# Optimization experiments

Hardware: AMD Instinct MI355X
Metric: run time of the kernel (lower is better)

Reference implementation:

```python
import jax, jax.numpy as jnp
from jax import lax

D_MODEL = 1024
BATCH = 16
SEQ = 256
DEPTH = 2
DEC_BATCH = 2
DEC_SEQ = 2048

GRID_W = 64
N_EVEN = (DEPTH + 1) // 2
N_ODD = DEPTH // 2
N_DIR = 2
CONV_W = D_MODEL
CONV_TAPS = 3
WKV_W = D_MODEL
WKV_HEAD_DIM = 64
WKV_HEADS = WKV_W // WKV_HEAD_DIM
DECAY_RANK = 64
ICLR_RANK = 64
GN_EPS = 64e-5
GLA_HEADS = 4
GLA_DK_TOTAL = D_MODEL // 2
GLA_DV_TOTAL = D_MODEL
GLA_DK = GLA_DK_TOTAL // GLA_HEADS
GLA_DV = GLA_DV_TOTAL // GLA_HEADS
GLA_GATE_RANK = 16
GLA_GATE_NORM = 16.0
GLA_CHUNK = 64
EVEN_IN = 4 * CONV_W + 4 * WKV_W
ODD_IN = 2 * GLA_DK_TOTAL + 2 * GLA_DV_TOTAL
EVEN_SPLITS = [CONV_W, 2 * CONV_W, 3 * CONV_W, 4 * CONV_W, 4 * CONV_W + WKV_W, 4 * CONV_W + 2 * WKV_W, 4 * CONV_W + 3 * WKV_W]
ODD_SPLITS = [GLA_DK_TOTAL, 2 * GLA_DK_TOTAL, 2 * GLA_DK_TOTAL + GLA_DV_TOTAL]
NORM_EPS = 1e-6


def _rmsnorm(x, g):
    xf = x.astype(jnp.float32)
    y = xf * lax.rsqrt(jnp.mean(xf * xf, axis=-1, keepdims=True) + NORM_EPS)
    return (y * g.astype(jnp.float32)).astype(x.dtype)


def _short_conv(u, w, row_len):
    b, t, ch = u.shape
    ug = u.reshape(b, t // row_len, row_len, ch)
    up = jnp.pad(ug, ((0, 0), (0, 0), (1, 1), (0, 0)))
    y = w[0] * up[:, :, :-2] + w[1] * up[:, :, 1:-1] + w[2] * up[:, :, 2:]
    return y.reshape(b, t, ch)


def _orient(xf, xb):
    return jnp.stack([xf, jnp.flip(xb, axis=1)], axis=0)


def _unorient(o):
    return o[0] + jnp.flip(o[1], axis=1)


def _wkv7_scan(r, w, k, kk, a, v, s0):
    def step(s, inp):
        r_t, w_t, k_t, kk_t, a_t, v_t = inp
        s_kk = jnp.einsum('zbhvk,zbhk->zbhv', s, kk_t)
        s = (s * w_t[..., None, :] - s_kk[..., :, None] * (kk_t * a_t)[..., None, :]
             + v_t[..., :, None] * k_t[..., None, :])
        return s, jnp.einsum('zbhvk,zbhk->zbhv', s, r_t)
    xs = tuple(jnp.moveaxis(z, 2, 0) for z in (r, w, k, kk, a, v))
    s_fin, o = lax.scan(step, s0, xs)
    return jnp.moveaxis(o, 0, 2), s_fin


def _gla_chunk_scan(q, k, v, g, s0):
    z, b, t, h, _ = q.shape
    n = t // GLA_CHUNK

    def chunks(x):
        return x.reshape(z, b, n, GLA_CHUNK, h, x.shape[-1]).transpose(2, 0, 1, 4, 3, 5)

    mask = jnp.tril(jnp.ones((GLA_CHUNK, GLA_CHUNK), dtype=bool))

    def step(s, inp):
        q_c, k_c, v_c, g_c = inp
        bc = jnp.cumsum(g_c, axis=-2)
        b_last = bc[..., -1:, :]
        qe = q_c * jnp.exp(bc)
        ke = k_c * jnp.exp(-bc)
        att = jnp.where(mask, jnp.einsum('zbhid,zbhjd->zbhij', qe, ke), 0.0)
        o = jnp.einsum('zbhij,zbhje->zbhie', att, v_c) + jnp.einsum('zbhid,zbhde->zbhie', qe, s)
        s = (jnp.exp(b_last)[..., 0, :, None] * s
             + jnp.einsum('zbhjd,zbhje->zbhde', k_c * jnp.exp(b_last - bc), v_c))
        return s, o

    s_fin, o = lax.scan(step, s0, (chunks(q), chunks(k), chunks(v), chunks(g)))
    o = o.transpose(1, 2, 0, 4, 3, 5).reshape(z, b, t, h, v.shape[-1])
    return o, s_fin


def _mixer_conv_wkv(h, s0, row_len, w_in, w_out, conv_w, w0, w1, w2, a0, a1, a2,
                    k_k, k_a, r_k, ln_w, ln_b):
    f32 = jnp.float32
    b, t, _ = h.shape
    heads = lambda z: z.reshape(z.shape[:-1] + (WKV_HEADS, WKV_HEAD_DIM))
    u, gb, gc, zc, r, k, v, zw = jnp.split(h @ w_in, EVEN_SPLITS, axis=-1)
    o_conv = jax.nn.silu(zc) * gb * _short_conv(gc * u, conv_w, row_len)
    hf = h.astype(f32)
    w_raw = w0[:, None, None, :] + jnp.einsum('zbtr,zrc->zbtc', jnp.tanh(jnp.einsum('btd,zdr->zbtr', hf, w1)), w2)
    decay = jnp.exp(-jnp.exp(-jax.nn.softplus(-w_raw) - 0.5))
    iclr = jax.nn.sigmoid(a0[:, None, None, :] + jnp.einsum('zbtr,zrc->zbtc', jnp.einsum('btd,zdr->zbtr', hf, a1), a2))
    rf, kf, vf = r.astype(f32), k.astype(f32), v.astype(f32)
    kk = heads(kf * k_k)
    kk = kk / jnp.maximum(jnp.sqrt(jnp.sum(kk * kk, axis=-1, keepdims=True)), 1e-12)
    k_mod = heads(kf[None] * (1.0 + (iclr - 1.0) * k_a))
    decay_h, iclr_h = heads(decay), heads(iclr)
    rh, vh = heads(rf), heads(vf)
    o, s_fin = _wkv7_scan(_orient(rh, rh), _orient(decay_h[0], decay_h[1]), _orient(k_mod[0], k_mod[1]),
                          _orient(kk, kk), _orient(iclr_h[0], iclr_h[1]), _orient(vh, vh), s0.astype(f32))
    o = _unorient(o)
    mu = jnp.mean(o, axis=-1, keepdims=True)
    var = jnp.mean(jnp.square(o - mu), axis=-1, keepdims=True)
    gn = ((o - mu) * lax.rsqrt(var + GN_EPS)).reshape(b, t, WKV_W) * ln_w + ln_b
    bonus = jnp.sum(rh[None] * k_mod * r_k, axis=(0, -1))[..., None] * vh
    o_wkv = (gn + bonus.reshape(b, t, WKV_W)) * jax.nn.silu(zw.astype(f32))
    y = jnp.concatenate([o_conv, o_wkv.astype(h.dtype)], axis=-1) @ w_out
    return y, s_fin


def _mixer_gla(h, s0, w_in, w_out, gk1, gk2, gk_b, g_norm):
    f32 = jnp.float32
    b, t, _ = h.shape
    kh = lambda z: z.reshape(z.shape[:-1] + (GLA_HEADS, GLA_DK))
    vhd = lambda z: z.reshape(z.shape[:-1] + (GLA_HEADS, GLA_DV))
    q, k, v, zg = jnp.split(h @ w_in, ODD_SPLITS, axis=-1)
    hf = h.astype(f32)
    g = jax.nn.log_sigmoid(jnp.einsum('zbtr,zrc->zbtc', jnp.einsum('btd,zdr->zbtr', hf, gk1), gk2)
                           + gk_b[:, None, None, :]) / GLA_GATE_NORM
    g = kh(g)
    qh = kh(q.astype(f32) * GLA_DK ** -0.5)
    khh = kh(k.astype(f32))
    vh = vhd(v.astype(f32))
    o, s_fin = _gla_chunk_scan(_orient(qh, qh), _orient(khh, khh), _orient(vh, vh),
                               _orient(g[0], g[1]), s0.astype(f32))
    o = _unorient(o)
    o = o * lax.rsqrt(jnp.mean(o * o, axis=-1, keepdims=True) + NORM_EPS) * g_norm
    o = o.reshape(b, t, GLA_DV_TOTAL) * jax.nn.silu(zg.astype(f32))
    return o.astype(h.dtype) @ w_out, s_fin


def _trunk(x, cvec, s_wkv, s_gla, row_len, norm_g, ada_w, ada_b, final_g, even, odd):
    f32 = jnp.float32
    new_wkv, new_gla = [], []
    cf = jax.nn.silu(cvec.astype(f32))
    for l in range(DEPTH):
        mod = cf @ ada_w[l].astype(f32) + ada_b[l].astype(f32)
        shift, scale, gate = jnp.split(mod[:, None, :], 3, axis=-1)
        h = (_rmsnorm(x, norm_g[l]).astype(f32) * (1.0 + scale) + shift).astype(x.dtype)
        i = l // 2
        if l % 2 == 0:
            y, s = _mixer_conv_wkv(h, jnp.swapaxes(s_wkv[:, i], 0, 1), row_len, *[p[i] for p in even])
            new_wkv.append(jnp.swapaxes(s, 0, 1))
        else:
            y, s = _mixer_gla(h, jnp.swapaxes(s_gla[:, i], 0, 1), *[p[i] for p in odd])
            new_gla.append(jnp.swapaxes(s, 0, 1))
        x = (x.astype(f32) + gate * y.astype(f32)).astype(x.dtype)
    return _rmsnorm(x, final_g), jnp.stack(new_wkv, axis=1), jnp.stack(new_gla, axis=1)


def setup_inputs(seed: int = 0) -> dict:
    key = jax.random.key(seed)
    ks = iter(jax.random.split(key, 40))
    f32 = jnp.float32
    nrm = lambda shape, s: jax.random.normal(next(ks), shape, f32) * s
    D = D_MODEL
    return {
        'x_prompt': nrm((BATCH, SEQ, D), 1.0),
        'x_sample': nrm((DEC_BATCH, DEC_SEQ, D), 1.0),
        'state_wkv': nrm((DEC_BATCH, N_EVEN, N_DIR, WKV_HEADS, WKV_HEAD_DIM, WKV_HEAD_DIM), 0.3),
        'state_gla': nrm((DEC_BATCH, N_ODD, N_DIR, GLA_HEADS, GLA_DK, GLA_DV), 0.3),
        'c': nrm((DEC_BATCH, D), 1.0),
        'c_ctx': nrm((D,), 1.0),
        'norm_g': 1.0 + nrm((DEPTH, D), 0.02),
        'ada_w': nrm((DEPTH, D, 3 * D), 0.5 * D ** -0.5),
        'ada_b': nrm((DEPTH, 3 * D), 0.01),
        'final_g': 1.0 + nrm((D,), 0.02),
        'e_w_in': nrm((N_EVEN, D, EVEN_IN), D ** -0.5),
        'e_w_out': nrm((N_EVEN, CONV_W + WKV_W, D), (CONV_W + WKV_W) ** -0.5),
        'conv_w': nrm((N_EVEN, CONV_TAPS, CONV_W), 0.5),
        'wkv_w0': jax.random.uniform(next(ks), (N_EVEN, N_DIR, WKV_W), f32, -6.0, 1.0),
        'wkv_w1': nrm((N_EVEN, N_DIR, D, DECAY_RANK), D ** -0.5),
        'wkv_w2': nrm((N_EVEN, N_DIR, DECAY_RANK, WKV_W), 0.1 * DECAY_RANK ** -0.5),
        'wkv_a0': nrm((N_EVEN, N_DIR, WKV_W), 0.5),
        'wkv_a1': nrm((N_EVEN, N_DIR, D, ICLR_RANK), D ** -0.5),
        'wkv_a2': nrm((N_EVEN, N_DIR, ICLR_RANK, WKV_W), 0.1 * ICLR_RANK ** -0.5),
        'wkv_k_k': 0.85 + nrm((N_EVEN, WKV_W), 0.1),
        'wkv_k_a': 1.0 + nrm((N_EVEN, WKV_W), 0.1),
        'wkv_r_k': nrm((N_EVEN, WKV_HEADS, WKV_HEAD_DIM), 0.1),
        'wkv_ln_w': 1.0 + nrm((N_EVEN, WKV_W), 0.02),
        'wkv_ln_b': nrm((N_EVEN, WKV_W), 0.01),
        'o_w_in': nrm((N_ODD, D, ODD_IN), D ** -0.5),
        'o_w_out': nrm((N_ODD, GLA_DV_TOTAL, D), GLA_DV_TOTAL ** -0.5),
        'gla_gk1': nrm((N_ODD, N_DIR, D, GLA_GATE_RANK), D ** -0.5),
        'gla_gk2': nrm((N_ODD, N_DIR, GLA_GATE_RANK, GLA_DK_TOTAL), GLA_GATE_RANK ** -0.5),
        'gla_gk_b': nrm((N_ODD, N_DIR, GLA_DK_TOTAL), 0.5),
        'gla_g_norm': 1.0 + nrm((N_ODD, GLA_DV), 0.02),
    }


def reference(x_prompt, x_sample, state_wkv, state_gla, c, c_ctx, norm_g, ada_w, ada_b, final_g,
              e_w_in, e_w_out, conv_w, wkv_w0, wkv_w1, wkv_w2, wkv_a0, wkv_a1, wkv_a2,
              wkv_k_k, wkv_k_a, wkv_r_k, wkv_ln_w, wkv_ln_b,
              o_w_in, o_w_out, gla_gk1, gla_gk2, gla_gk_b, gla_g_norm):
    even = (e_w_in, e_w_out, conv_w, wkv_w0, wkv_w1, wkv_w2, wkv_a0, wkv_a1, wkv_a2,
            wkv_k_k, wkv_k_a, wkv_r_k, wkv_ln_w, wkv_ln_b)
    odd = (o_w_in, o_w_out, gla_gk1, gla_gk2, gla_gk_b, gla_g_norm)
    n_ctx_req, ctx_len = x_prompt.shape[0], x_prompt.shape[1]
    zero_wkv = jnp.zeros((n_ctx_req,) + state_wkv.shape[1:], jnp.float32)
    zero_gla = jnp.zeros((n_ctx_req,) + state_gla.shape[1:], jnp.float32)
    y_prompt, new_state_wkv, new_state_gla = _trunk(x_prompt, c_ctx[None, :], zero_wkv, zero_gla, ctx_len,
                                                    norm_g, ada_w, ada_b, final_g, even, odd)
    y_sample, _, _ = _trunk(x_sample, c, state_wkv, state_gla, GRID_W,
                            norm_g, ada_w, ada_b, final_g, even, odd)
    return (y_prompt, y_sample, new_state_wkv, new_state_gla)
```

## Files before the change

### kernel.hip

```cpp
#include <hip/hip_runtime.h>
#include <hip/hip_cooperative_groups.h>
#include <cstdio>
namespace cg = cooperative_groups;

#define LAS __attribute__((address_space(3)))
typedef unsigned short bf16_t;
typedef short bf16x8 __attribute__((ext_vector_type(8)));
typedef float f32x4 __attribute__((ext_vector_type(4)));
typedef unsigned u32x4 __attribute__((ext_vector_type(4)));
typedef unsigned u32x2 __attribute__((ext_vector_type(2)));

#ifndef MULTI_LAUNCH
#define MULTI_LAUNCH 0
#endif

constexpr int D = 1024, NTOK = 8192, NPTOK = 4096;
constexpr int N0 = 8448;
constexpr int N1 = 3328;
constexpr int NTHR = 512;
constexpr int LDS_MAIN = 139264;
constexpr int LDS_BYTES = LDS_MAIN + 256;

constexpr size_t MB = 1024 * 1024;
constexpr size_t WS_CTL = 0;
// ... 108 lines not shown
#define PG8_SA(b, h) (((b) * 2 + (h)) * HTB)
#define PG8_SB(b, h) ((4 + (b) * 2 + (h)) * HTB)
#define PG8_STAGE(bufoff, gbase, voff) do { _Pragma("unroll") for (int _i = 0; _i < 2; ++_i) \
        __builtin_amdgcn_global_load_lds((const unsigned*)((const char*)(gbase) + (voff)[_i]), (LAS unsigned*)(lds + (bufoff) + ldsw + _i * 8192), 16, 0, 0); } while (0)
#define PG8_LDA(dst, b, h) do { _Pragma("unroll") for (int m = 0; m < 4; ++m) _Pragma("unroll") for (int k = 0; k < 2; ++k) dst[m][k] = *(const LAS bf16x8*)(lds + PG8_SA(b, h) + aoff + m * 2048 + k * 1024); } while (0)
#define PG8_LDB(dst, b, h) do { _Pragma("unroll") for (int n = 0; n < 2; ++n) _Pragma("unroll") for (int k = 0; k < 2; ++k) dst[n][k] = *(const LAS bf16x8*)(lds + PG8_SB(b, h) + boff + n * 2048 + k * 1024); } while (0)
#define PG8_MMA(ai, bj, At, Bt) do { __builtin_amdgcn_s_setprio(1); _Pragma("unroll") for (int m = 0; m < 4; ++m) _Pragma("unroll") for (int n = 0; n < 2; ++n) _Pragma("unroll") for (int k = 0; k < 2; ++k) \
        acc[ai][bj][m][n] = __builtin_amdgcn_mfma_f32_16x16x32_bf16(Bt[n][k], At[m][k], acc[ai][bj][m][n], 0, 0, 0); __builtin_amdgcn_s_setprio(0); } while (0)
#define PG8_WAIT_V(n) asm volatile("s_waitcnt vmcnt(" #n ")" ::: "memory")
#define PG8_WAIT_L(n) asm volatile("s_waitcnt lgkmcnt(" #n ")" ::: "memory")
#define PG8_BAR __builtin_amdgcn_s_barrier()
#define PG8_SCHED __builtin_amdgcn_sched_barrier(0)
    Unit cur, nxt; int ui = 0;
    if (!S.next(0, cur)) return;
    f32x4 acc[2][2][4][2];
#pragma unroll
    for (int a = 0; a < 2; ++a)
#pragma unroll
        for (int b = 0; b < 2; ++b)
#pragma unroll
            for (int m = 0; m < 4; ++m)
#pragma unroll
                for (int n = 0; n < 2; ++n) acc[a][b][m][n] = (f32x4){0.f, 0.f, 0.f, 0.f};
    bf16x8 At[4][2], B0[2][2], B1[2][2];
    const char* cA = (const char*)g.A + (size_t)cur.pm * tstep + (size_t)cur.ks * ksb; const char* cB = (const char*)g.Bt + (size_t)cur.pn * tstep + (size_t)cur.ks * ksb;
    PG8_STAGE(PG8_SB(0, 0), cB, voffB); PG8_STAGE(PG8_SA(0, 0), cA, voffA); PG8_STAGE(PG8_SB(0, 1), cB + hstep, voffB); PG8_STAGE(PG8_SA(0, 1), cA + hstep, voffA);
    if (wr == 1) PG8_BAR;
    PG8_WAIT_V(4); PG8_BAR;
    PG8_STAGE(PG8_SB(1, 0), cB + kstep, voffB); PG8_STAGE(PG8_SA(1, 0), cA + kstep, voffA); PG8_STAGE(PG8_SB(1, 1), cB + hstep + kstep, voffB);
    PG8_WAIT_V(6); PG8_BAR;
    for (;;) {
        const bool has_next = S.next(ui + 1, nxt);
        const char* nA = has_next ? (const char*)g.A + (size_t)nxt.pm * tstep + (size_t)nxt.ks * ksb : cA; const char* nB = has_next ? (const char*)g.Bt + (size_t)nxt.pn * tstep + (size_t)nxt.ks * ksb : cB;
        for (int t = 0; t < nt; t += 2) {
            const bool last = (t == nt - 2);
            const char* a1 = cA + (size_t)(t + 1) * kstep;
            const char* a2 = last ? nA : cA + (size_t)(t + 2) * kstep; const char* b2 = last ? nB : cB + (size_t)(t + 2) * kstep;
            const char* a3 = a2 + kstep; const char* b3 = b2 + kstep;
            PG8_LDB(B0, 0, 0); PG8_SCHED; PG8_LDA(At, 0, 0); PG8_STAGE(PG8_SA(1, 1), a1 + hstep, voffA);
            PG8_WAIT_L(8); PG8_BAR; PG8_WAIT_L(0); PG8_MMA(0, 0, At, B0); PG8_BAR; PG8_SCHED;
            PG8_LDB(B1, 0, 1); PG8_STAGE(PG8_SB(0, 0), b2, voffB);
            PG8_BAR; PG8_WAIT_L(0); PG8_MMA(0, 1, At, B1); PG8_BAR;
            PG8_LDA(At, 0, 1); PG8_STAGE(PG8_SA(0, 0), a2, voffA);
            PG8_BAR; PG8_WAIT_L(0); PG8_MMA(1, 0, At, B0); PG8_BAR; PG8_SCHED;
            PG8_STAGE(PG8_SB(0, 1), b2 + hstep, voffB);
            PG8_WAIT_V(6); PG8_BAR; PG8_MMA(1, 1, At, B1); PG8_BAR;
            PG8_LDB(B0, 1, 0); PG8_SCHED; PG8_LDA(At, 1, 0); PG8_STAGE(PG8_SA(0, 1), a2 + hstep, voffA);
            PG8_WAIT_L(8); PG8_BAR; PG8_WAIT_L(0); PG8_MMA(0, 0, At, B0); PG8_BAR; PG8_SCHED;
            PG8_LDB(B1, 1, 1); PG8_STAGE(PG8_SB(1, 0), b3, voffB);
            PG8_BAR; PG8_WAIT_L(0); PG8_MMA(0, 1, At, B1); PG8_BAR;
            PG8_LDA(At, 1, 1); PG8_STAGE(PG8_SA(1, 0), a3, voffA);
            PG8_BAR; PG8_WAIT_L(0); PG8_MMA(1, 0, At, B0); PG8_BAR; PG8_SCHED;
            PG8_STAGE(PG8_SB(1, 1), b3 + hstep, voffB);
            PG8_WAIT_V(6); PG8_BAR; PG8_MMA(1, 1, At, B1); PG8_BAR;
        }
        E(acc, cur, wr, wc, fr, fq);
        if (!has_next) break;
#pragma unroll
        for (int a = 0; a < 2; ++a)
#pragma unroll
            for (int b = 0; b < 2; ++b)
#pragma unroll
                for (int m = 0; m < 4; ++m)
#pragma unroll
                    for (int n = 0; n < 2; ++n) acc[a][b][m][n] = (f32x4){0.f, 0.f, 0.f, 0.f};
        cur = nxt; cA = nA; cB = nB; ++ui;
    }
    PG8_WAIT_V(0);
    if (wr == 0) PG8_BAR;
    PG8_BAR;
#undef PG8_SA
#undef PG8_SB
#undef PG8_STAGE
#undef PG8_LDA
#undef PG8_LDB
#undef PG8_MMA
#undef PG8_WAIT_V
#undef PG8_WAIT_L
#undef PG8_BAR
#undef PG8_SCHED
}
}

__device__ void transpose_tile(const float* __restrict__ src, int ldsrc, int N, int k0, int n0, bf16_t* __restrict__ dst, int lddst, int dstrow0, float* tile) {
    const int tid = threadIdx.x;
    for (int i = tid; i < 4096; i += NTHR) { const int kk = i >> 6, nn = i & 63; float v = 0.f; if (n0 + nn < N) v = src[(size_t)(k0 + kk) * ldsrc + n0 + nn]; tile[kk * 65 + nn] = v; }
    __syncthreads();
    for (int i = tid; i < 2048; i += NTHR) { const int nn = i >> 5, kp = (i & 31) * 2;
        if (n0 + nn < N) *(unsigned*)(dst + (size_t)(dstrow0 + n0 + nn) * lddst + k0 + kp) = pack2(tile[kp * 65 + nn], tile[(kp + 1) * 65 + nn]); }
    __syncthreads();
}

__device__ void phase_prologue(const Params& p, float* lds) {
    const int tid = threadIdx.x;
    unsigned char* ws = p.ws;
    bf16_t* BT0 = (bf16_t*)(ws + WS_BT0); bf16_t* WT0O = (bf16_t*)(ws + WS_WT0O); bf16_t* BT1 = (bf16_t*)(ws + WS_BT1); bf16_t* WT1O = (bf16_t*)(ws + WS_WT1O);
    float* MOD = (float*)(ws + WS_MOD);
    constexpr int NGEMV = 192, NT = 3680;
    for (int it = blockIdx.x; it < NGEMV + NT; it += gridDim.x) {
        if (it < NGEMV) {
            const int l = it / 96, j0 = (it % 96) * 32;
            float* sc = lds;
            float* red = lds + 3072;
            for (int i = tid; i < 3072; i += NTHR) { const int cnd = i >> 10, k = i & 1023; const float v = cnd == 0 ? p.in[5][k] : p.in[4][(cnd - 1) * 1024 + k]; sc[i] = silu(v); }
            __syncthreads();
            const int col = tid & 31, ksp = tid >> 5;
            float a0 = 0.f, a1 = 0.f, a2 = 0.f;
            const float* w = p.in[7] + (size_t)l * 1024 * 3072 + j0 + col;
#pragma unroll 16
            for (int k = ksp * 64; k < ksp * 64 + 64; ++k) { const float wv = w[(size_t)k * 3072]; a0 += sc[k] * wv; a1 += sc[1024 + k] * wv; a2 += sc[2048 + k] * wv; }
            red[(ksp * 3 + 0) * 32 + col] = a0; red[(ksp * 3 + 1) * 32 + col] = a1; red[(ksp * 3 + 2) * 32 + col] = a2;
            __syncthreads();
            if (tid < 96) { const int cnd = tid >> 5, cc = tid & 31; float s = 0.f; for (int q = 0; q < 16; ++q) s += red[(q * 3 + cnd) * 32 + cc];
                MOD[(l * 3 + cnd) * 3072 + j0 + cc] = s + p.in[8][l * 3072 + j0 + cc]; }
            __syncthreads();
        } else {
            int t = it - NGEMV;
            const float* src; int ldsrc, N; bf16_t* dst; int lddst, drow0, nnt;
            if (t < 2048) { src = p.in[10]; ldsrc = 8192; N = 8192; dst = BT0; lddst = 1024; drow0 = 0; nnt = 128; }
            else if (t < 2048 + 32) { t -= 2048; const int z = t >> 4; t &= 15; src = p.in[14] + (size_t)z * 1024 * 64; ldsrc = 64; N = 64; dst = BT0; lddst = 1024; drow0 = 8192 + z * 64; nnt = 1; }
            else if (t < 2048 + 64) { t -= 2048 + 32; const int z = t >> 4; t &= 15; src = p.in[17] + (size_t)z * 1024 * 64; ldsrc = 64; N = 64; dst = BT0; lddst = 1024; drow0 = 8320 + z * 64; nnt = 1; }
            else if (t < 2112 + 512) { t -= 2112; src = p.in[11]; ldsrc = 1024; N = 1024; dst = WT0O; lddst = 2048; drow0 = 0; nnt = 16; }
            else if (t < 2624 + 768) { t -= 2624; src = p.in[24]; ldsrc = 3072; N = 3072; dst = BT1; lddst = 1024; drow0 = 0; nnt = 48; }
            else if (t < 3392 + 32) { t -= 3392; const int z = t >> 4; t &= 15; src = p.in[26] + (size_t)z * 1024 * 16; ldsrc = 16; N = 16; dst = BT1; lddst = 1024; drow0 = 3072 + z * 16; nnt = 1; }
            else { t -= 3424; src = p.in[25]; ldsrc = 1024; N = 1024; dst = WT1O; lddst = 1024; drow0 = 0; nnt = 16; }
            const int kt = t / nnt, ntile = t % nnt;
            transpose_tile(src, ldsrc, N, kt * 64, ntile * 64, dst, lddst, drow0, lds);
        }
    }
    { u32x4* z = (u32x4*)(BT1 + (size_t)3104 * 1024); const int n = 224 * 1024 * 2 / 16;
      for (int i = blockIdx.x * NTHR + tid; i < n; i += gridDim.x * NTHR) z[i] = (u32x4){0u, 0u, 0u, 0u}; }
}

__device__ void phase_h(const Params& p, int layer) {
    const int tid = threadIdx.x, wave = tid >> 6, lane = tid & 63;
    unsigned char* ws = p.ws;
    const float* MOD = (const float*)(ws + WS_MOD);
    bf16_t* H = (bf16_t*)(ws + WS_H);
    float* X1 = (float*)(ws + WS_X1);
    const float* Y = (const float*)(ws + WS_P);
    for (int tok = blockIdx.x * 8 + wave; tok < NTOK; tok += gridDim.x * 8) {
        const float* xr = tok < NPTOK ? p.in[0] + (size_t)tok * D : p.in[1] + (size_t)(tok - NPTOK) * D;
        const int cond = tok < NPTOK ? 0 : 1 + ((tok - NPTOK) >> 11);
        f32x4 xv[4]; float ss = 0.f;
#pragma unroll
        for (int i = 0; i < 4; ++i) { const int idx = i * 256 + lane * 4; xv[i] = *(const f32x4*)(xr + idx);
            if (layer == 1) { const f32x4 ya = *(const f32x4*)(Y + (size_t)tok * D + idx), yb = *(const f32x4*)(Y + (size_t)NTOK * D + (size_t)tok * D + idx);
                const f32x4 gt = *(const f32x4*)(MOD + (0 * 3 + cond) * 3072 + 2048 + idx);
                xv[i] = xv[i] + gt * (ya + yb); *(f32x4*)(X1 + (size_t)tok * D + idx) = xv[i]; }
            ss += xv[i][0] * xv[i][0] + xv[i][1] * xv[i][1] + xv[i][2] * xv[i][2] + xv[i][3] * xv[i][3]; }
        ss = wave_sum(ss);
        const float rstd = rsqrtf(ss * (1.f / 1024.f) + 1e-6f);
#pragma unroll
        for (int i = 0; i < 4; ++i) { const int idx = i * 256 + lane * 4;
            const f32x4 g = *(const f32x4*)(p.in[6] + layer * D + idx);
            const f32x4 sh = *(const f32x4*)(MOD + (layer * 3 + cond) * 3072 + idx), sc = *(const f32x4*)(MOD + (layer * 3 + cond) * 3072 + 1024 + idx);
            f32x4 h;
#pragma unroll
            for (int j = 0; j < 4; ++j) h[j] = xv[i][j] * rstd * g[j] * (1.f + sc[j]) + sh[j];
            u32x2 w; w.x = pack2(h[0], h[1]); w.y = pack2(h[2], h[3]);
            *(u32x2*)(H + (size_t)tok * D + idx) = w; }
    }
}

__device__ __forceinline__ f32x4 mma_nt(const bf16_t* A, int lda, const bf16_t* B, int ldb, int K, f32x4 acc, int fr, int fq) {
    for (int k0 = 0; k0 < K; k0 += 32) {
        const bf16x8 a = *(const bf16x8*)(A + fr * lda + k0 + fq * 8);
        const bf16x8 b = *(const bf16x8*)(B + fr * ldb + k0 + fq * 8);
        acc = __builtin_amdgcn_mfma_f32_16x16x32_bf16(a, b, acc, 0, 0, 0);
    }
    return acc;
}
__device__ __forceinline__ bf16x8 pack8(float a0, float a1, float a2, float a3, float a4, float a5, float a6, float a7) {
    u32x4 w; w.x = pack2(a0, a1); w.y = pack2(a2, a3); w.z = pack2(a4, a5); w.w = pack2(a6, a7);
    return __builtin_bit_cast(bf16x8, w);
}
__device__ __forceinline__ float dpp_add(float v, float o) { return v + o; }
__device__ __forceinline__ float wave_sum_fast(float v) {
    v += __int_as_float(__builtin_amdgcn_update_dpp(0, __float_as_int(v), 0xB1, 0xF, 0xF, true));
    v += __int_as_float(__builtin_amdgcn_update_dpp(0, __float_as_int(v), 0x4E, 0xF, 0xF, true));
    v += __int_as_float(__builtin_amdgcn_update_dpp(0, __float_as_int(v), 0x141, 0xF, 0xF, true));
    v += __int_as_float(__builtin_amdgcn_update_dpp(0, __float_as_int(v), 0x140, 0xF, 0xF, true));
    v += __shfl_xor(v, 16, 64); v += __shfl_xor(v, 32, 64);
    return v;
}
__device__ __forceinline__ float fast_tanh(float x) { const float e = __expf(2.f * x); return 1.f - 2.f * __builtin_amdgcn_rcpf(1.f + e); }
__device__ __forceinline__ bf16x8 pack8h(float a0, float a1, float a2, float a3, float a4, float a5, float a6, float a7) {
    u32x4 w; w.x = pk2(a0, a1); w.y = pk2(a2, a3); w.z = pk2(a4, a5); w.w = pk2(a6, a7);
    return __builtin_bit_cast(bf16x8, w);
}

__device__ void wkv_unit(const Params& p, int u, float* ldsf) {
    const int tid0 = threadIdx.x, lane0 = tid0 & 63, w = __builtin_amdgcn_readfirstlane(tid0 >> 6), fr0 = lane0 & 15, fq0 = lane0 >> 4;
    unsigned char* ws = p.ws;
    unsigned char* lds = (unsigned char*)ldsf;
    const bf16_t* P = (const bf16_t*)(ws + WS_P);
    bf16_t* OD = (bf16_t*)(ws + WS_X1);
    float* BON = (float*)(ws + WS_BON);
    int z, b, hd, sgm, seqT, tok0; bool sample; const int T = 256;
    if (u < 512) { sample = true; z = u >> 8; b = (u >> 7) & 1; hd = (u >> 3) & 15; sgm = u & 7; seqT = 2048; tok0 = NPTOK + b * 2048; }
    else { const int q = u - 512; sample = false; z = q >> 8; b = (q >> 4) & 15; hd = q & 15; sgm = 0; seqT = 256; tok0 = b * 256; }
    const int qbase = sgm * 256;
    bf16_t* RHO = (bf16_t*)(ws + WS_H);
    float* GH = (float*)(ws + WS_BT0);
    bf16_t* TLW = (bf16_t*)(lds + 0);
    bf16_t* TLA = (bf16_t*)(lds + 9216);
    float* HT = (float*)(lds + 18432);
    bf16_t* KTr = (bf16_t*)(lds + 20480);
    bf16_t* BTr = (bf16_t*)(lds + 29696);
    bf16_t* KKH = (bf16_t*)(lds + 38912);
    bf16_t* RH = (bf16_t*)(lds + 48128);
    const bf16_t* VS = (const bf16_t*)(lds + 113664 + 2 * 8192);
// ... 242 lines not shown
    }
}

__device__ void phase_mix0(const Params& p, float* lds, int rep) {
    unsigned* ctr = (unsigned*)(p.ws + WS_CTL) + rep * 32;
    int* slot = (int*)(lds + LDS_MAIN / 4);
    constexpr int NSCAN = 1024, NCONV = 512;
    for (;;) {
        if (threadIdx.x == 0) *slot = (int)atomicAdd(ctr, 1u);
        __syncthreads();
        const int it = *slot;
        __syncthreads();
        if (it >= NSCAN + NCONV) break;
        if (it < NSCAN) wkv_unit(p, it, lds); else conv_tile(p, it - NSCAN);
    }
}

__device__ __forceinline__ float quad_sum(float v) {
    v += __int_as_float(__builtin_amdgcn_update_dpp(0, __float_as_int(v), 0xB1, 0xF, 0xF, true));
    v += __int_as_float(__builtin_amdgcn_update_dpp(0, __float_as_int(v), 0x4E, 0xF, 0xF, true));
    return v;
}
__device__ void phase_wkv_post(const Params& p) {
    const int tid = threadIdx.x, wave = tid >> 6, lane = tid & 63;
    unsigned char* ws = p.ws;
    const bf16_t* P = (const bf16_t*)(ws + WS_P);
    const bf16_t* OD = (const bf16_t*)(ws + WS_X1);
    const float* BON = (const float*)(ws + WS_BON);
    bf16_t* OC = (bf16_t*)(ws + WS_OC);
    const int hh = lane >> 2, ch0 = hh * 64 + (lane & 3) * 16;
    for (int tok = blockIdx.x * 8 + wave; tok < NTOK; tok += gridDim.x * 8) {
        const bf16_t* row = P + (size_t)tok * N0;
        u32x4 a0[2], a1[2], vv[2], zz[2];
#pragma unroll
        for (int h = 0; h < 2; ++h) { a0[h] = *(const u32x4*)(OD + (size_t)tok * 1024 + ch0 + h * 8); a1[h] = *(const u32x4*)(OD + ((size_t)NTOK + tok) * 1024 + ch0 + h * 8);
            vv[h] = *(const u32x4*)(row + 6144 + ch0 + h * 8); zz[h] = *(const u32x4*)(row + 7168 + ch0 + h * 8); }
        const float bon = BON[(size_t)tok * 16 + hh] + BON[((size_t)NTOK + tok) * 16 + hh];
        float o[16]; float s1 = 0.f;
#pragma unroll
        for (int h = 0; h < 2; ++h)
#pragma unroll
            for (int q = 0; q < 4; ++q) { o[h * 8 + 2 * q] = bflo(a0[h][q]) + bflo(a1[h][q]); o[h * 8 + 2 * q + 1] = bfhi(a0[h][q]) + bfhi(a1[h][q]); s1 += o[h * 8 + 2 * q] + o[h * 8 + 2 * q + 1]; }
        const float mu = quad_sum(s1) * (1.f / 64.f);
        float s2 = 0.f;
#pragma unroll
        for (int i = 0; i < 16; ++i) { o[i] -= mu; s2 += o[i] * o[i]; }
        const float rs = rsqrtf(quad_sum(s2) * (1.f / 64.f) + 64e-5f);
        float res[16];
#pragma unroll
        for (int g4 = 0; g4 < 4; ++g4) { const f32x4 lw4 = *(const f32x4*)(p.in[22] + ch0 + g4 * 4), lb4 = *(const f32x4*)(p.in[23] + ch0 + g4 * 4);
#pragma unroll
            for (int e = 0; e < 4; ++e) { const int i = g4 * 4 + e; const unsigned vw = vv[i >> 3][(i & 7) >> 1], zw_ = zz[i >> 3][(i & 7) >> 1];
                const float v1 = (i & 1) ? bfhi(vw) : bflo(vw), z1 = (i & 1) ? bfhi(zw_) : bflo(zw_);
                res[i] = (o[i] * rs * lw4[e] + lb4[e] + bon * v1) * silu(z1); } }
#pragma unroll
        for (int h = 0; h < 2; ++h) { u32x4 w4; w4.x = pk2(res[h * 8 + 0], res[h * 8 + 1]); w4.y = pk2(res[h * 8 + 2], res[h * 8 + 3]); w4.z = pk2(res[h * 8 + 4], res[h * 8 + 5]); w4.w = pk2(res[h * 8 + 6], res[h * 8 + 7]);
            *(u32x4*)(OC + (size_t)tok * 2048 + 1024 + ch0 + h * 8) = w4; }
    }
}

constexpr size_t WS_QE = WS_H;
constexpr size_t WS_KDT = WS_BT0;
constexpr size_t WS_VT = WS_OC + (size_t)NTOK * 1024 * 2;
constexpr size_t WS_EBL = WS_BON + (size_t)2 * NTOK * 16 * 4;
constexpr size_t WS_ATT = WS_P + 52 * MB;

__device__ void gla_a_item(const Params& p, int item, float* ldsf) {
    const int tid = threadIdx.x, lane = tid & 63, w = __builtin_amdgcn_readfirstlane(tid >> 6), fr = lane & 15, fq = lane >> 4;
    unsigned char* ws = p.ws;
    const bf16_t* P1 = (const bf16_t*)(ws + WS_P);
    float* OD = (float*)(ws + WS_P2);
    bf16_t* QEg = (bf16_t*)(ws + WS_QE); bf16_t* KDTg = (bf16_t*)(ws + WS_KDT); bf16_t* VTg = (bf16_t*)(ws + WS_VT); float* EBLg = (float*)(ws + WS_EBL);
    const int hd = item & 3, c = (item >> 2) & 127, z = item >> 9, tok0 = c * 64;
    bf16_t* QE = (bf16_t*)ldsf;
    bf16_t* KE = QE + 64 * 136;
    bf16_t* VT = KE + 64 * 136;
    bf16_t* ATT = VT + 256 * 72;
    float* G = (float*)(ATT + 64 * 72);
    float* L1G = G + 64 * 132;
    float* GK2 = L1G + 1024;
    for (int i = tid; i < 1024; i += NTHR) { const int t = i >> 4, r = i & 15; L1G[i] = bf2f(P1[(size_t)(tok0 + t) * N1 + 3072 + z * 16 + r]); }
    for (int i = tid; i < 2048; i += NTHR) { const int r = i >> 7, d = i & 127; GK2[i] = p.in[27][(size_t)(z * 16 + r) * 512 + hd * 128 + d]; }
#pragma unroll
    for (int ps = 0; ps < 4; ++ps) { const int t = ps * 16 + (tid >> 5), e8 = (tid & 31) * 8;
        const u32x4 v8 = *(const u32x4*)(P1 + (size_t)(tok0 + t) * N1 + 1024 + hd * 256 + e8);
        VT[(e8 + 0) * 72 + t] = (bf16_t)(v8.x & 0xFFFF); VT[(e8 + 1) * 72 + t] = (bf16_t)(v8.x >> 16); VT[(e8 + 2) * 72 + t] = (bf16_t)(v8.y & 0xFFFF); VT[(e8 + 3) * 72 + t] = (bf16_t)(v8.y >> 16);
        VT[(e8 + 4) * 72 + t] = (bf16_t)(v8.z & 0xFFFF); VT[(e8 + 5) * 72 + t] = (bf16_t)(v8.z >> 16); VT[(e8 + 6) * 72 + t] = (bf16_t)(v8.w & 0xFFFF); VT[(e8 + 7) * 72 + t] = (bf16_t)(v8.w >> 16); }
    const int d = tid & 127, tq = tid >> 7;
    const float gbias = p.in[28][z * 512 + hd * 128 + d];
    bf16_t qraw[16], kraw[16];
#pragma unroll
    for (int i = 0; i < 16; ++i) { const size_t row = (size_t)(tok0 + tq * 16 + i) * N1; qraw[i] = P1[row + hd * 128 + d]; kraw[i] = P1[row + 512 + hd * 128 + d]; }
    __syncthreads();
    { float run = 0.f;
#pragma unroll 4
      for (int i = 0; i < 16; ++i) { const int t = z ? (tq * 16 + 15 - i) : (tq * 16 + i);
        float x = gbias;
#pragma unroll
        for (int r = 0; r < 16; ++r) x += L1G[t * 16 + r] * GK2[r * 128 + d];
        const float ls = fminf(x, 0.f) - __logf(1.f + __expf(-fabsf(x)));
        run += ls * (1.f / 16.f);
        G[t * 132 + d] = run; } }
    __syncthreads();
    { const int lastr = z ? 0 : 15;
      const float t0 = G[(0 + lastr) * 132 + d], t1 = G[(16 + lastr) * 132 + d], t2 = G[(32 + lastr) * 132 + d], t3 = G[(48 + lastr) * 132 + d];
      const float blast = t0 + t1 + t2 + t3;
      float off;
      if (z == 0) off = tq == 0 ? 0.f : (tq == 1 ? t0 : (tq == 2 ? t0 + t1 : t0 + t1 + t2));
      else off = tq == 3 ? 0.f : (tq == 2 ? t3 : (tq == 1 ? t3 + t2 : t3 + t2 + t1));
      if (tq == 0) EBLg[(size_t)(z * 128 + c) * 512 + hd * 128 + d] = __expf(blast);
      unsigned kdp[8];
#pragma unroll
      for (int i = 0; i < 16; ++i) { const int t = tq * 16 + i;
        const float bc = G[t * 132 + d] + off;
        const float q = bf2f(qraw[i]) * 0.08838834764831845f, k = bf2f(kraw[i]);
        const bf16_t qe = f2bf(q * __expf(bc));
        QE[t * 136 + d] = qe; KE[t * 136 + d] = f2bf(k * __expf(-bc));
        QEg[((size_t)z * NTOK + tok0 + t) * 512 + hd * 128 + d] = qe;
        const unsigned kd = (unsigned)f2bf(k * __expf(blast - bc));
        if (i & 1) kdp[i >> 1] |= kd << 16; else kdp[i >> 1] = kd; }
      bf16_t* kdst = KDTg + ((size_t)(((z * 128 + c) * 4 + hd) * 128 + d)) * 64 + tq * 16;
      *(u32x4*)kdst = (u32x4){kdp[0], kdp[1], kdp[2], kdp[3]}; *(u32x4*)(kdst + 8) = (u32x4){kdp[4], kdp[5], kdp[6], kdp[7]}; }
    __syncthreads();
    if (z == 0) {
#pragma unroll
        for (int q4 = 0; q4 < 4; ++q4) { const int idx = q4 * NTHR + tid; const int e = idx >> 3, t8 = (idx & 7) * 8;
            *(u32x4*)(VTg + ((size_t)((c * 4 + hd) * 256 + e)) * 64 + t8) = *(const u32x4*)(VT + e * 72 + t8); } }
#pragma unroll
    for (int q2 = 0; q2 < 2; ++q2) { const int tA = 2 * w + q2, ia = tA >> 2, ja = tA & 3;
        f32x4 a4 = (f32x4){0.f, 0.f, 0.f, 0.f};
        if (z ? (ja >= ia) : (ja <= ia)) a4 = mma_nt(QE + ia * 16 * 136, 136, KE + ja * 16 * 136, 136, 128, a4, fr, fq);
#pragma unroll
        for (int jj = 0; jj < 4; ++jj) { const int i = ia * 16 + fq * 4 + jj, j = ja * 16 + fr; const bool keep = z ? (j >= i) : (j <= i); ATT[i * 72 + j] = f2bf(keep ? a4[jj] : 0.f); } }
    __syncthreads();
    { bf16_t* ATTg = (bf16_t*)(ws + WS_ATT) + ((size_t)((z * 128 + c) * 4 + hd)) * 4096;
      const int i = tid >> 3, j8 = (tid & 7) * 8;
      *(u32x4*)(ATTg + i * 64 + j8) = *(const u32x4*)(ATT + i * 72 + j8); }
    __syncthreads();
}

__device__ void phase_gla_a(const Params& p, float* lds) {
    for (int it = blockIdx.x; it < 1024; it += gridDim.x) gla_a_item(p, it, lds);
}

struct GlaFrags { bf16x8 kdt[2]; u32x4 vts; u32x4 qes[2]; bf16x8 att[2]; f32x4 ebl; };

__device__ void gla_b_unit(const Params& p, int u, float* ldsf) {
    const int tid = threadIdx.x, lane = tid & 63, w = __builtin_amdgcn_readfirstlane(tid >> 6), fr = lane & 15, fq = lane >> 4;
    unsigned char* ws = p.ws;
    float* OD = (float*)(ws + WS_P2);
    const bf16_t* QEg = (const bf16_t*)(ws + WS_QE); const bf16_t* KDTg = (const bf16_t*)(ws + WS_KDT); const bf16_t* VTg = (const bf16_t*)(ws + WS_VT); const float* EBLg = (const float*)(ws + WS_EBL);
    const bf16_t* ATTg = (const bf16_t*)(ws + WS_ATT);
    int z, b, hd, eq, nch, ch0; bool sample;
    if (u < 64) { sample = true; z = u >> 5; b = (u >> 4) & 1; hd = (u >> 2) & 3; eq = u & 3; nch = 32; ch0 = 64 + b * 32; }
    else { const int q = u - 64; sample = false; z = q >> 8; b = (q >> 4) & 15; hd = (q >> 2) & 3; eq = q & 3; nch = 4; ch0 = b * 4; }
    bf16_t* ST = (bf16_t*)ldsf;
    bf16_t* VTL = ST + 2 * 64 * 136;
    bf16_t* QEL = VTL + 2 * 64 * 72;
    f32x4 Sacc[4];
    if (sample) { const float* s0 = p.in[3] + ((size_t)((b * 2 + z) * 4 + hd)) * 32768 + eq * 64 + fr;
#pragma unroll
        for (int et = 0; et < 4; ++et)
#pragma unroll
            for (int jj = 0; jj < 4; ++jj) Sacc[et][jj] = s0[(size_t)(w * 16 + fq * 4 + jj) * 256 + et * 16]; }
    else {
#pragma unroll
        for (int et = 0; et < 4; ++et) Sacc[et] = (f32x4){0.f, 0.f, 0.f, 0.f}; }
    const int it = w >> 1, e2 = (w & 1) * 2;
    const int ve = tid >> 3, vt8 = (tid & 7) * 8;
#define GLB_LOAD(F, c_) do { const int cc_ = (c_); \
        _Pragma("unroll") for (int ks = 0; ks < 2; ++ks) { (F).kdt[ks] = *(const bf16x8*)(KDTg + ((size_t)(((z * 128 + cc_) * 4 + hd) * 128 + w * 16 + fr)) * 64 + ks * 32 + fq * 8); \
            (F).att[ks] = *(const bf16x8*)(ATTg + ((size_t)((z * 128 + cc_) * 4 + hd)) * 4096 + (it * 16 + fr) * 64 + ks * 32 + fq * 8); } \
        (F).vts = *(const u32x4*)(VTg + ((size_t)((cc_ * 4 + hd) * 256 + eq * 64 + ve)) * 64 + vt8); \
        _Pragma("unroll") for (int h_ = 0; h_ < 2; ++h_) (F).qes[h_] = *(const u32x4*)(QEg + ((size_t)z * NTOK + cc_ * 64 + ve) * 512 + hd * 128 + h_ * 64 + vt8); \
        (F).ebl = *(const f32x4*)(EBLg + (size_t)(z * 128 + cc_) * 512 + hd * 128 + w * 16 + fq * 4); } while (0)
#define GLB_STEP(CUR, NX2, ci_) do { const int ci = (ci_); if (ci < nch) { \
        const int c = ch0 + (z ? nch - 1 - ci : ci); \
        bf16_t* STc = ST + (ci & 1) * 64 * 136; bf16_t* VTc = VTL + (ci & 1) * 64 * 72; \
        _Pragma("unroll") for (int et = 0; et < 4; ++et) { u32x2 v2; v2.x = pk2(Sacc[et][0], Sacc[et][1]); v2.y = pk2(Sacc[et][2], Sacc[et][3]); \
            *(u32x2*)(STc + (et * 16 + fr) * 136 + w * 16 + fq * 4) = v2; } \
        *(u32x4*)(VTc + ve * 72 + vt8) = (CUR).vts; \
        bf16_t* QEc = QEL + (ci & 1) * 64 * 136; \
        *(u32x4*)(QEc + ve * 136 + vt8) = (CUR).qes[0]; *(u32x4*)(QEc + ve * 136 + 64 + vt8) = (CUR).qes[1]; \
        if (ci + 2 < nch) GLB_LOAD(NX2, ch0 + (z ? nch - 3 - ci : ci + 2)); \
        lds_barrier(); \
        _Pragma("unroll") for (int et = 0; et < 4; ++et) { Sacc[et] = Sacc[et] * (CUR).ebl; \
            _Pragma("unroll") for (int ks = 0; ks < 2; ++ks) { const bf16x8 vf = *(const bf16x8*)(VTc + (et * 16 + fr) * 72 + ks * 32 + fq * 8); \
                Sacc[et] = __builtin_amdgcn_mfma_f32_16x16x32_bf16((CUR).kdt[ks], vf, Sacc[et], 0, 0, 0); } } \
        _Pragma("unroll") for (int q2 = 0; q2 < 2; ++q2) { f32x4 o = (f32x4){0.f, 0.f, 0.f, 0.f}; \
            _Pragma("unroll") for (int ks = 0; ks < 2; ++ks) { const bf16x8 vf = *(const bf16x8*)(VTc + ((e2 + q2) * 16 + fr) * 72 + ks * 32 + fq * 8); \
                o = __builtin_amdgcn_mfma_f32_16x16x32_bf16((CUR).att[ks], vf, o, 0, 0, 0); } \
            _Pragma("unroll") for (int ks = 0; ks < 4; ++ks) { const bf16x8 bS = *(const bf16x8*)(STc + ((e2 + q2) * 16 + fr) * 136 + ks * 32 + fq * 8); \
                const bf16x8 aq = *(const bf16x8*)(QEc + (it * 16 + fr) * 136 + ks * 32 + fq * 8); \
                o = __builtin_amdgcn_mfma_f32_16x16x32_bf16(aq, bS, o, 0, 0, 0); } \
            _Pragma("unroll") for (int jj = 0; jj < 4; ++jj) OD[((size_t)z * NTOK + c * 64 + it * 16 + fq * 4 + jj) * 1024 + hd * 256 + eq * 64 + (e2 + q2) * 16 + fr] = o[jj]; } } } while (0)
    GlaFrags fa, fb, fc;
    GLB_LOAD(fa, ch0 + (z ? nch - 1 : 0));
    GLB_LOAD(fb, ch0 + (z ? nch - 2 : 1));
    __syncthreads();
#pragma unroll 1
    for (int ci3 = 0; ci3 < nch; ci3 += 3) { GLB_STEP(fa, fc, ci3); GLB_STEP(fb, fa, ci3 + 1); GLB_STEP(fc, fb, ci3 + 2); }
#undef GLB_STEP
#undef GLB_LOAD
    if (!sample) { float* so = p.out + (size_t)2 * NPTOK * D + 2097152 + ((size_t)((b * 2 + z) * 4 + hd)) * 32768 + eq * 64 + fr;
#pragma unroll
        for (int et = 0; et < 4; ++et)
// ... 200 lines not shown
```

Before: 858.1 us.

## Prefetch-pipeline weight transposes with wider tiles and vectorize GLA stores

```diff
diff --git a/kernel.hip b/kernel.hip
--- a/kernel.hip
+++ b/kernel.hip
@@ -214,52 +214,73 @@
 }
 }
 
-__device__ void transpose_tile(const float* __restrict__ src, int ldsrc, int N, int k0, int n0, bf16_t* __restrict__ dst, int lddst, int dstrow0, float* tile) {
-    const int tid = threadIdx.x;
-    for (int i = tid; i < 4096; i += NTHR) { const int kk = i >> 6, nn = i & 63; float v = 0.f; if (n0 + nn < N) v = src[(size_t)(k0 + kk) * ldsrc + n0 + nn]; tile[kk * 65 + nn] = v; }
-    __syncthreads();
-    for (int i = tid; i < 2048; i += NTHR) { const int nn = i >> 5, kp = (i & 31) * 2;
-        if (n0 + nn < N) *(unsigned*)(dst + (size_t)(dstrow0 + n0 + nn) * lddst + k0 + kp) = pack2(tile[kp * 65 + nn], tile[(kp + 1) * 65 + nn]); }
-    __syncthreads();
+struct TJob { const float* src; bf16_t* dst; int ldsrc, N, lddst, drow0, k0, n0; };
+__device__ __forceinline__ TJob tjob_of(const Params& p, int t) {
+    unsigned char* ws = p.ws;
+    bf16_t* BT0 = (bf16_t*)(ws + WS_BT0); bf16_t* WT0O = (bf16_t*)(ws + WS_WT0O); bf16_t* BT1 = (bf16_t*)(ws + WS_BT1); bf16_t* WT1O = (bf16_t*)(ws + WS_WT1O);
+    TJob j; int nnt;
+    if (t < 1024) { j.src = p.in[10]; j.ldsrc = 8192; j.N = 8192; j.dst = BT0; j.lddst = 1024; j.drow0 = 0; nnt = 64; }
+    else if (t < 1024 + 32) { t -= 1024; const int z = t >> 4; t &= 15; j.src = p.in[14] + (size_t)z * 1024 * 64; j.ldsrc = 64; j.N = 64; j.dst = BT0; j.lddst = 1024; j.drow0 = 8192 + z * 64; nnt = 1; }
+    else if (t < 1024 + 64) { t -= 1024 + 32; const int z = t >> 4; t &= 15; j.src = p.in[17] + (size_t)z * 1024 * 64; j.ldsrc = 64; j.N = 64; j.dst = BT0; j.lddst = 1024; j.drow0 = 8320 + z * 64; nnt = 1; }
+    else if (t < 1088 + 256) { t -= 1088; j.src = p.in[11]; j.ldsrc = 1024; j.N = 1024; j.dst = WT0O; j.lddst = 2048; j.drow0 = 0; nnt = 8; }
+    else if (t < 1344 + 384) { t -= 1344; j.src = p.in[24]; j.ldsrc = 3072; j.N = 3072; j.dst = BT1; j.lddst = 1024; j.drow0 = 0; nnt = 24; }
+    else if (t < 1728 + 32) { t -= 1728; const int z = t >> 4; t &= 15; j.src = p.in[26] + (size_t)z * 1024 * 16; j.ldsrc = 16; j.N = 16; j.dst = BT1; j.lddst = 1024; j.drow0 = 3072 + z * 16; nnt = 1; }
+    else { t -= 1760; j.src = p.in[25]; j.ldsrc = 1024; j.N = 1024; j.dst = WT1O; j.lddst = 1024; j.drow0 = 0; nnt = 8; }
+    j.k0 = (t / nnt) * 64; j.n0 = (t % nnt) * 128; return j;
+}
+__device__ __forceinline__ void tjob_load(const TJob& j, f32x4 (&r)[4]) {
+    const int tid = threadIdx.x, c4 = (tid & 31) * 4;
+#pragma unroll
+    for (int i = 0; i < 4; ++i) { const int kk = (tid >> 5) + 16 * i;
+        r[i] = (j.n0 + c4 < j.N) ? *(const f32x4*)(j.src + (size_t)(j.k0 + kk) * j.ldsrc + j.n0 + c4) : (f32x4){0.f, 0.f, 0.f, 0.f}; }
 }
 
 __device__ void phase_prologue(const Params& p, float* lds) {
     const int tid = threadIdx.x;
     unsigned char* ws = p.ws;
-    bf16_t* BT0 = (bf16_t*)(ws + WS_BT0); bf16_t* WT0O = (bf16_t*)(ws + WS_WT0O); bf16_t* BT1 = (bf16_t*)(ws + WS_BT1); bf16_t* WT1O = (bf16_t*)(ws + WS_WT1O);
+    bf16_t* BT1 = (bf16_t*)(ws + WS_BT1);
     float* MOD = (float*)(ws + WS_MOD);
-    constexpr int NGEMV = 192, NT = 3680;
-    for (int it = blockIdx.x; it < NGEMV + NT; it += gridDim.x) {
-        if (it < NGEMV) {
-            const int l = it / 96, j0 = (it % 96) * 32;
-            float* sc = lds;
-            float* red = lds + 3072;
-            for (int i = tid; i < 3072; i += NTHR) { const int cnd = i >> 10, k = i & 1023; const float v = cnd == 0 ? p.in[5][k] : p.in[4][(cnd - 1) * 1024 + k]; sc[i] = silu(v); }
-            __syncthreads();
-            const int col = tid & 31, ksp = tid >> 5;
-            float a0 = 0.f, a1 = 0.f, a2 = 0.f;
-            const float* w = p.in[7] + (size_t)l * 1024 * 3072 + j0 + col;
+    constexpr int NGEMV = 192, NT = 1888;
+    for (int it = blockIdx.x; it < NGEMV; it += gridDim.x) {
+        const int l = it / 96, j0 = (it % 96) * 32;
+        float* sc = lds;
+        float* red = lds + 3072;
+        for (int i = tid; i < 3072; i += NTHR) { const int cnd = i >> 10, k = i & 1023; const float v = cnd == 0 ? p.in[5][k] : p.in[4][(cnd - 1) * 1024 + k]; sc[i] = silu(v); }
+        __syncthreads();
+        const int col = tid & 31, ksp = tid >> 5;
+        float a0 = 0.f, a1 = 0.f, a2 = 0.f;
+        const float* w = p.in[7] + (size_t)l * 1024 * 3072 + j0 + col;
 #pragma unroll 16
-            for (int k = ksp * 64; k < ksp * 64 + 64; ++k) { const float wv = w[(size_t)k * 3072]; a0 += sc[k] * wv; a1 += sc[1024 + k] * wv; a2 += sc[2048 + k] * wv; }
-            red[(ksp * 3 + 0) * 32 + col] = a0; red[(ksp * 3 + 1) * 32 + col] = a1; red[(ksp * 3 + 2) * 32 + col] = a2;
-            __syncthreads();
-            if (tid < 96) { const int cnd = tid >> 5, cc = tid & 31; float s = 0.f; for (int q = 0; q < 16; ++q) s += red[(q * 3 + cnd) * 32 + cc];
-                MOD[(l * 3 + cnd) * 3072 + j0 + cc] = s + p.in[8][l * 3072 + j0 + cc]; }
-            __syncthreads();
-        } else {
-            int t = it - NGEMV;
-            const float* src; int ldsrc, N; bf16_t* dst; int lddst, drow0, nnt;
-            if (t < 2048) { src = p.in[10]; ldsrc = 8192; N = 8192; dst = BT0; lddst = 1024; drow0 = 0; nnt = 128; }
-            else if (t < 2048 + 32) { t -= 2048; const int z = t >> 4; t &= 15; src = p.in[14] + (size_t)z * 1024 * 64; ldsrc = 64; N = 64; dst = BT0; lddst = 1024; drow0 = 8192 + z * 64; nnt = 1; }
-            else if (t < 2048 + 64) { t -= 2048 + 32; const int z = t >> 4; t &= 15; src = p.in[17] + (size_t)z * 1024 * 64; ldsrc = 64; N = 64; dst = BT0; lddst = 1024; drow0 = 8320 + z * 64; nnt = 1; }
-            else if (t < 2112 + 512) { t -= 2112; src = p.in[11]; ldsrc = 1024; N = 1024; dst = WT0O; lddst = 2048; drow0 = 0; nnt = 16; }
-            else if (t < 2624 + 768) { t -= 2624; src = p.in[24]; ldsrc = 3072; N = 3072; dst = BT1; lddst = 1024; drow0 = 0; nnt = 48; }
-            else if (t < 3392 + 32) { t -= 3392; const int z = t >> 4; t &= 15; src = p.in[26] + (size_t)z * 1024 * 16; ldsrc = 16; N = 16; dst = BT1; lddst = 1024; drow0 = 3072 + z * 16; nnt = 1; }
-            else { t -= 3424; src = p.in[25]; ldsrc = 1024; N = 1024; dst = WT1O; lddst = 1024; drow0 = 0; nnt = 16; }
-            const int kt = t / nnt, ntile = t % nnt;
-            transpose_tile(src, ldsrc, N, kt * 64, ntile * 64, dst, lddst, drow0, lds);
-        }
-    }
+        for (int k = ksp * 64; k < ksp * 64 + 64; ++k) { const float wv = w[(size_t)k * 3072]; a0 += sc[k] * wv; a1 += sc[1024 + k] * wv; a2 += sc[2048 + k] * wv; }
+        red[(ksp * 3 + 0) * 32 + col] = a0; red[(ksp * 3 + 1) * 32 + col] = a1; red[(ksp * 3 + 2) * 32 + col] = a2;
+        __syncthreads();
+        if (tid < 96) { const int cnd = tid >> 5, cc = tid & 31; float s = 0.f; for (int q = 0; q < 16; ++q) s += red[(q * 3 + cnd) * 32 + cc];
+            MOD[(l * 3 + cnd) * 3072 + j0 + cc] = s + p.in[8][l * 3072 + j0 + cc]; }
+        __syncthreads();
+    }
+    { float* tile = lds;
+      int it = (int)((blockIdx.x + 64u) % gridDim.x);
+      f32x4 cur[4], nxt[4];
+      TJob jc = tjob_of(p, it < NT ? it : 0);
+      if (it < NT) tjob_load(jc, cur);
+      for (; it < NT; it += gridDim.x) {
+          const int c4 = (tid & 31) * 4;
+#pragma unroll
+          for (int i = 0; i < 4; ++i) { const int kk = (tid >> 5) + 16 * i; tile[kk * 129 + c4] = cur[i][0]; tile[kk * 129 + c4 + 1] = cur[i][1]; tile[kk * 129 + c4 + 2] = cur[i][2]; tile[kk * 129 + c4 + 3] = cur[i][3]; }
+          const int itn = it + gridDim.x;
+          const TJob jn = tjob_of(p, itn < NT ? itn : 0);
+          if (itn < NT) tjob_load(jn, nxt);
+          __syncthreads();
+#pragma unroll
+          for (int q = 0; q < 2; ++q) { const int idx = tid + q * NTHR; const int nn = idx >> 3, k8 = (idx & 7) * 8;
+              if (jc.n0 + nn < jc.N) { u32x4 o; o.x = pk2(tile[(k8 + 0) * 129 + nn], tile[(k8 + 1) * 129 + nn]); o.y = pk2(tile[(k8 + 2) * 129 + nn], tile[(k8 + 3) * 129 + nn]);
+                  o.z = pk2(tile[(k8 + 4) * 129 + nn], tile[(k8 + 5) * 129 + nn]); o.w = pk2(tile[(k8 + 6) * 129 + nn], tile[(k8 + 7) * 129 + nn]);
+                  *(u32x4*)(jc.dst + (size_t)(jc.drow0 + jc.n0 + nn) * jc.lddst + jc.k0 + k8) = o; } }
+          __syncthreads();
+          jc = jn;
+#pragma unroll
+          for (int i = 0; i < 4; ++i) cur[i] = nxt[i];
+      } }
     { u32x4* z = (u32x4*)(BT1 + (size_t)3104 * 1024); const int n = 224 * 1024 * 2 / 16;
       for (int i = blockIdx.x * NTHR + tid; i < n; i += gridDim.x * NTHR) z[i] = (u32x4){0u, 0u, 0u, 0u}; }
 }
@@ -668,7 +689,7 @@
     for (int i = tid; i < 1024; i += NTHR) { const int t = i >> 4, r = i & 15; L1G[i] = bf2f(P1[(size_t)(tok0 + t) * N1 + 3072 + z * 16 + r]); }
     for (int i = tid; i < 2048; i += NTHR) { const int r = i >> 7, d = i & 127; GK2[i] = p.in[27][(size_t)(z * 16 + r) * 512 + hd * 128 + d]; }
 #pragma unroll
-    for (int ps = 0; ps < 4; ++ps) { const int t = ps * 16 + (tid >> 5), e8 = (tid & 31) * 8;
+    for (int ps = 0; ps < 4; ++ps) { const int t = lane, e8 = (ps * 8 + w) * 8;
         const u32x4 v8 = *(const u32x4*)(P1 + (size_t)(tok0 + t) * N1 + 1024 + hd * 256 + e8);
         VT[(e8 + 0) * 72 + t] = (bf16_t)(v8.x & 0xFFFF); VT[(e8 + 1) * 72 + t] = (bf16_t)(v8.x >> 16); VT[(e8 + 2) * 72 + t] = (bf16_t)(v8.y & 0xFFFF); VT[(e8 + 3) * 72 + t] = (bf16_t)(v8.y >> 16);
         VT[(e8 + 4) * 72 + t] = (bf16_t)(v8.z & 0xFFFF); VT[(e8 + 5) * 72 + t] = (bf16_t)(v8.z >> 16); VT[(e8 + 6) * 72 + t] = (bf16_t)(v8.w & 0xFFFF); VT[(e8 + 7) * 72 + t] = (bf16_t)(v8.w >> 16); }
@@ -702,12 +723,14 @@
         const float q = bf2f(qraw[i]) * 0.08838834764831845f, k = bf2f(kraw[i]);
         const bf16_t qe = f2bf(q * __expf(bc));
         QE[t * 136 + d] = qe; KE[t * 136 + d] = f2bf(k * __expf(-bc));
-        QEg[((size_t)z * NTOK + tok0 + t) * 512 + hd * 128 + d] = qe;
         const unsigned kd = (unsigned)f2bf(k * __expf(blast - bc));
         if (i & 1) kdp[i >> 1] |= kd << 16; else kdp[i >> 1] = kd; }
       bf16_t* kdst = KDTg + ((size_t)(((z * 128 + c) * 4 + hd) * 128 + d)) * 64 + tq * 16;
       *(u32x4*)kdst = (u32x4){kdp[0], kdp[1], kdp[2], kdp[3]}; *(u32x4*)(kdst + 8) = (u32x4){kdp[4], kdp[5], kdp[6], kdp[7]}; }
     __syncthreads();
+#pragma unroll
+    for (int q2 = 0; q2 < 2; ++q2) { const int idx = q2 * NTHR + tid; const int t = idx >> 4, d8 = (idx & 15) * 8;
+        *(u32x4*)(QEg + ((size_t)z * NTOK + tok0 + t) * 512 + hd * 128 + d8) = *(const u32x4*)(QE + t * 136 + d8); }
     if (z == 0) {
 #pragma unroll
         for (int q4 = 0; q4 < 4; ++q4) { const int idx = q4 * NTHR + tid; const int e = idx >> 3, t8 = (idx & 7) * 8;
```

Result: faster. 804.5 us (-6.2%).
